# Optimization experiments

Hardware: AMD Instinct MI355X
Metric: run time of the kernel (lower is better)

Reference implementation:

```python
import math
import jax, jax.numpy as jnp
from jax import lax
import numpy as np

D_MODEL = 2048
BATCH = 1
SEQ = 8192
DEPTH = 2

F32 = jnp.float32
GRID_W = 64
CTX_LEN = 256
GROUP_W = 512
MIX_W = 4 * GROUP_W
CONV_W = GROUP_W
CONV_K = 3
DIFF_HEADS = 4
DIFF_QK_DIM = 64
DIFF_V_DIM = 2 * DIFF_QK_DIM
DIFF_QK_W = DIFF_HEADS * 2 * DIFF_QK_DIM
DIFF_V_W = DIFF_HEADS * DIFF_V_DIM
DIFF_SCALE = DIFF_QK_DIM ** -0.5
SSD_HEADS = 8
SSD_HEAD_DIM = 64
SSD_INNER = SSD_HEADS * SSD_HEAD_DIM
SSD_GROUPS = 2
SSD_STATE = 128
SSD_BC_W = SSD_GROUPS * SSD_STATE
SSD_XBC_W = SSD_INNER + 2 * SSD_BC_W
SSD_DT_W = 2 * SSD_HEADS
SSD_CONV_K = 3
SSD_CHUNK = 128
MLA_HEADS = 4
MLA_NOPE = 128
MLA_ROPE = 64
MLA_V = 128
MLA_Q_RANK = 384
MLA_KV_RANK = 256
MLA_SCALE = (MLA_NOPE + MLA_ROPE) ** -0.5
ROPE_DIM = 64
ROPE_BASE = 10000.0
Q_BLOCK = 128
D_FF = -(-8 * D_MODEL // (3 * 256)) * 256
ALPHA = (2 * DEPTH) ** 0.25
BETA = (8 * DEPTH) ** -0.25
LN_EPS = 1e-5
RMS_EPS = 1e-6
IN_SIZES = (CONV_W, CONV_W, CONV_W,
            DIFF_QK_W, DIFF_QK_W, DIFF_V_W,
            SSD_INNER, SSD_XBC_W, SSD_DT_W,
            MLA_Q_RANK, MLA_KV_RANK, MLA_ROPE)
IN_W = sum(IN_SIZES)
IN_SPLITS = tuple(int(v) for v in np.cumsum(IN_SIZES)[:-1])


def _layer_norm(x, g, b):
    xf = x.astype(F32)
    xc = xf - jnp.mean(xf, axis=-1, keepdims=True)
    var = jnp.mean(xc * xc, axis=-1, keepdims=True)
    return (xc * lax.rsqrt(var + LN_EPS) * g + b).astype(x.dtype)


def _rms(x):
    xf = x.astype(F32)
    return (xf * lax.rsqrt(jnp.mean(xf * xf, axis=-1, keepdims=True) + RMS_EPS)).astype(x.dtype)


def _dwconv_centred(x, w):
    k, ch = w.shape
    return lax.conv_general_dilated(x, w[:, None, :].astype(x.dtype), window_strides=(1,),
                                    padding=[((k - 1) // 2, k // 2)],
                                    dimension_numbers=('NWC', 'WIO', 'NWC'),
                                    feature_group_count=ch)


def _rope_2d_tables(n_tokens, dim):
    n_rows = n_tokens // GRID_W
    row = jnp.repeat(jnp.arange(n_rows, dtype=F32), GRID_W)
    col = jnp.tile(jnp.arange(GRID_W, dtype=F32), n_rows)
    axis_dim = dim // 2
    inv_freq = jnp.power(ROPE_BASE, -jnp.arange(0, axis_dim, 2, dtype=F32) / axis_dim)
    ang_r = row[:, None] * inv_freq
    ang_c = col[:, None] * inv_freq
    ang = jnp.concatenate([ang_r, ang_r, ang_c, ang_c], axis=-1)
    return jnp.cos(ang), jnp.sin(ang)


def _apply_rope_2d(x, cos, sin):
    half = x.shape[-1] // 2
    qtr = half // 2
    def rot(v):
        return jnp.concatenate([-v[..., qtr:], v[..., :qtr]], axis=-1)
    rotated = jnp.concatenate([rot(x[..., :half]), rot(x[..., half:])], axis=-1)
    return (x * cos[:, None, :] + rotated * sin[:, None, :]).astype(x.dtype)


def _to_blocks(a):
    b, s = a.shape[:2]
    return jnp.moveaxis(a.reshape((b, s // Q_BLOCK, Q_BLOCK) + a.shape[2:]), 1, 0)


def _from_blocks(a):
    a = jnp.moveaxis(a, 0, 1)
    return a.reshape((a.shape[0], a.shape[1] * a.shape[2]) + a.shape[3:])


def _flip_seq(a, reverse):
    return jnp.flip(a, axis=1) if reverse else a


def _segsum(a):
    t = a.shape[-1]
    a_rep = jnp.broadcast_to(a[..., :, None], a.shape + (t,))
    seg = jnp.cumsum(jnp.where(jnp.tril(jnp.ones((t, t), bool), -1), a_rep, 0.0), axis=-2)
    return jnp.where(jnp.tril(jnp.ones((t, t), bool)), seg, -jnp.inf)


def _ssd_chunked(x, dt, a_neg, bm, cm, init_state, need_y):
    b, l, h, p = x.shape
    n = bm.shape[-1]
    nc = l // SSD_CHUNK
    xdt = (x.astype(F32) * dt[..., None]).reshape(b, nc, SSD_CHUNK, h, p)
    bc = bm.astype(F32).reshape(b, nc, SSD_CHUNK, h, n)
    a = jnp.moveaxis((dt * a_neg).reshape(b, nc, SSD_CHUNK, h), 3, 1)
    a_cum = jnp.cumsum(a, axis=-1)
    decay_to_end = jnp.exp(a_cum[..., -1:] - a_cum)
    states = jnp.einsum('bclhn,bhcl,bclhp->bchpn', bc, decay_to_end, xdt)
    states = jnp.concatenate([init_state.astype(F32)[:, None], states], axis=1)
    chunk_decay = jnp.exp(_segsum(jnp.pad(a_cum[..., -1], ((0, 0), (0, 0), (1, 0)))))
    states = jnp.einsum('bhzc,bchpn->bzhpn', chunk_decay, states)
    final_state = states[:, -1]
    if not need_y:
        return None, final_state
    cc = cm.astype(F32).reshape(b, nc, SSD_CHUNK, h, n)
    scores = jnp.einsum('bclhn,bcshn->bhcls', cc, bc) * jnp.exp(_segsum(a))
    y_diag = jnp.einsum('bhcls,bcshp->bclhp', scores, xdt)
    y_off = jnp.einsum('bclhn,bchpn,bhcl->bclhp', cc, states[:, :-1], jnp.exp(a_cum))
    return (y_diag + y_off).reshape(b, l, h, p), final_state


def _short_conv_mixer(lat, ctx, conv_w, need_ctx):
    def mix(bg, cg, u):
        return bg * _dwconv_centred(cg * u, conv_w)
    return mix(*lat), (mix(*ctx) if need_ctx else None)


def _diff_attention(lat, ctx, cos, sin, lam_params, subln_w, layer, need_ctx):
    q_l, k_l, v_l = lat
    q_c, k_c, v_c = ctx
    bsz, n_lat = q_l.shape[:2]
    n_ctx = q_c.shape[1]
    h, d = DIFF_HEADS, DIFF_QK_DIM
    lam_init = 0.8 - 0.6 * math.exp(-0.3 * layer)
    lp = lam_params.astype(F32)
    lam = jnp.exp(jnp.sum(lp[0] * lp[1])) - jnp.exp(jnp.sum(lp[2] * lp[3])) + lam_init

    def rope(a):
        return _apply_rope_2d(a.reshape(bsz, n_lat, 2 * h, d), cos, sin).reshape(bsz, n_lat, h, 2, d)

    k_ch = k_c.reshape(bsz, n_ctx, h, 2, d)
    v_ch = v_c.reshape(bsz, n_ctx, h, DIFF_V_DIM)
    keys = jnp.concatenate([rope(k_l), k_ch], axis=1)
    vals = jnp.concatenate([v_l.reshape(bsz, n_lat, h, DIFF_V_DIM), v_ch], axis=1)

    def attend(q, kk, vv):
        s = jnp.einsum('bqhmd,bkhmd->bhmqk', q, kk).astype(F32) * DIFF_SCALE
        p = jax.nn.softmax(s, axis=-1)
        attn = p[:, :, 0] - lam * p[:, :, 1]
        o = jnp.einsum('bhqk,bkhe->bqhe', attn.astype(vv.dtype), vv)
        o = _rms(o) * subln_w * (1.0 - lam_init)
        return o.reshape(o.shape[0], o.shape[1], h * DIFF_V_DIM)

    o_l = _from_blocks(lax.map(lambda qb: attend(qb, keys, vals), _to_blocks(rope(q_l))))
    o_c = attend(q_c.reshape(bsz, n_ctx, h, 2, d), k_ch, v_ch) if need_ctx else None
    return o_l, o_c


def _ssd_mixer(lat, ctx, conv_w, conv_b, dt_bias, a_log, d_skip, norm_w, need_ctx):
    a_neg = -jnp.exp(a_log.astype(F32))
    rep = SSD_HEADS // SSD_GROUPS

    def prep(z, xbc, dt_raw):
        b_, n_ = xbc.shape[:2]
        xbc = jax.nn.silu(_dwconv_centred(xbc, conv_w) + conv_b)
        xs, bm, cm = jnp.split(xbc, (SSD_INNER, SSD_INNER + SSD_BC_W), axis=-1)
        bm = jnp.repeat(bm.reshape(b_, n_, SSD_GROUPS, SSD_STATE), rep, axis=2)
        cm = jnp.repeat(cm.reshape(b_, n_, SSD_GROUPS, SSD_STATE), rep, axis=2)
        dt = jax.nn.softplus(dt_raw.reshape(b_, n_, 2, SSD_HEADS).astype(F32) + dt_bias.astype(F32))
        return z, xs.reshape(b_, n_, SSD_HEADS, SSD_HEAD_DIM), bm, cm, dt

    z_l, x_l, b_l, c_l, dt_l = prep(*lat)
    z_c, x_c, b_c, c_c, dt_c = prep(*ctx)
    bsz = x_l.shape[0]
    dsk = d_skip.astype(F32)[:, None]
    y_l = x_l.astype(F32) * dsk
    y_c = x_c.astype(F32) * dsk if need_ctx else None
    for direction in range(2):
        rev = direction == 1
        init = jnp.zeros((bsz, SSD_HEADS, SSD_HEAD_DIM, SSD_STATE), F32)
        yc_dir, ctx_state = _ssd_chunked(_flip_seq(x_c, rev), _flip_seq(dt_c[:, :, direction], rev), a_neg[direction],
                                         _flip_seq(b_c, rev), _flip_seq(c_c, rev), init, need_ctx)
        yl_dir, _ = _ssd_chunked(_flip_seq(x_l, rev), _flip_seq(dt_l[:, :, direction], rev), a_neg[direction],
                                 _flip_seq(b_l, rev), _flip_seq(c_l, rev), ctx_state, True)
        y_l = y_l + _flip_seq(yl_dir, rev)
        if need_ctx:
            y_c = y_c + _flip_seq(yc_dir, rev)

    def gate_norm(y, z):
        b_, n_ = z.shape[:2]
        g = y.reshape(b_, n_, SSD_INNER) * jax.nn.silu(z.astype(F32))
        g = _rms(g.reshape(b_, n_, SSD_GROUPS, SSD_INNER // SSD_GROUPS)).reshape(b_, n_, SSD_INNER)
        return (g * norm_w).astype(z.dtype)

    return gate_norm(y_l, z_l), (gate_norm(y_c, z_c) if need_ctx else None)


def _mla(lat, ctx, cos, sin, q_norm_w, kv_norm_w, w_q_up, w_kv_up, need_ctx):
    h = MLA_HEADS

    def queries(cq):
        b_, n_ = cq.shape[:2]
        q = ((_rms(cq) * q_norm_w) @ w_q_up).reshape(b_, n_, h, MLA_NOPE + MLA_ROPE)
        return q[..., :MLA_NOPE], q[..., MLA_NOPE:]

    def keys_values(ckv):
        b_, n_ = ckv.shape[:2]
        kv = ((_rms(ckv) * kv_norm_w) @ w_kv_up).reshape(b_, n_, h, MLA_NOPE + MLA_V)
        return kv[..., :MLA_NOPE], kv[..., MLA_NOPE:]

    cq_l, ckv_l, kr_l = lat
    cq_c, ckv_c, kr_c = ctx
    kn_l, v_l = keys_values(ckv_l)
    kn_c, v_c = keys_values(ckv_c)
    kr_l = _apply_rope_2d(kr_l[:, :, None, :], cos, sin)[:, :, 0]
    kn = jnp.concatenate([kn_l, kn_c], axis=1)
    kr = jnp.concatenate([kr_l, kr_c], axis=1)
    vv = jnp.concatenate([v_l, v_c], axis=1)

    def attend(qn, qr, k_n, k_r, v):
        s = (jnp.einsum('bqhd,bkhd->bhqk', qn, k_n) + jnp.einsum('bqhr,bkr->bhqk', qr, k_r)).astype(F32) * MLA_SCALE
        p = jax.nn.softmax(s, axis=-1)
        o = jnp.einsum('bhqk,bkhd->bqhd', p.astype(v.dtype), v)
        return o.reshape(o.shape[0], o.shape[1], h * MLA_V)

    qn_l, qr_l = queries(cq_l)
    qr_l = _apply_rope_2d(qr_l, cos, sin)
    o_l = _from_blocks(lax.map(lambda qb: attend(qb[0], qb[1], kn, kr, vv), (_to_blocks(qn_l), _to_blocks(qr_l))))
    if need_ctx:
        qn_c, qr_c = queries(cq_c)
        o_c = attend(qn_c, qr_c, kn_c, kr_c, v_c)
    else:
        o_c = None
    return o_l, o_c


# ... rest of the reference not shown
```

## Files before the change

kernel.hip:

```cpp
#include <hip/hip_runtime.h>
#include <hip/hip_cooperative_groups.h>
#include <cstdio>
#include <cstdint>
namespace cg = cooperative_groups;

#ifndef MK_ONE_LAUNCH
#define MK_ONE_LAUNCH 1
#endif

constexpr int DM = 2048, SEQ = 8192, NCTX = 256, MROWS = SEQ + NCTX;
constexpr int INW = 5376;
constexpr int DFF = 5632;
constexpr int NPH = 23;
constexpr int C_BG = 0, C_CG = 512, C_U = 1024, C_DQ = 1536, C_DK = 2048, C_DV = 2560, C_Z = 3072, C_XBC = 3584, C_CQ = 4608, C_CKV = 4992, C_KR = 5248, C_DT = 5312;
constexpr float ALPHA_F = 1.4142135623730951f;

__device__ __forceinline__ int ltid() { int t = threadIdx.x; asm volatile("" : "+v"(t)); return t; }
__device__ __forceinline__ int lbid() { int b = blockIdx.x; asm volatile("" : "+s"(b)); return b; }

__device__ const float2 ROPE_TAB[2048] = {
  {1.000000000e+00f, 0.000000000e+00f}, {1.000000000e+00f, 0.000000000e+00f}, {1.000000000e+00f, 0.000000000e+00f}, {1.000000000e+00f, 0.000000000e+00f}, {1.000000000e+00f, 0.000000000e+00f}, {1.000000000e+00f, 0.000000000e+00f}, {1.000000000e+00f, 0.000000000e+00f}, {1.000000000e+00f, 0.000000000e+00f},
  {1.000000000e+00f, 0.000000000e+00f}, {1.000000000e+00f, 0.000000000e+00f}, {1.000000000e+00f, 0.000000000e+00f}, {1.000000000e+00f, 0.000000000e+00f}, {1.000000000e+00f, 0.000000000e+00f}, {1.000000000e+00f, 0.000000000e+00f}, {1.000000000e+00f, 0.000000000e+00f}, {1.000000000e+00f, 0.000000000e+00f},
  {5.403023059e-01f, 8.414709848e-01f}, {8.460091064e-01f, 5.331684460e-01f}, {9.504152809e-01f, 3.109835909e-01f}, {9.842302348e-01f, 1.768921847e-01f}, {9.950041651e-01f, 9.983341813e-02f}, {9.984192778e-01f, 5.620449919e-02f}, {9.995000417e-01f, 3.161750470e-02f}, {9.998418903e-01f, 1.778185709e-02f},
  {9.999500004e-01f, 9.999833111e-03f}, {9.999841887e-01f, 5.623383612e-03f}, {9.999950000e-01f, 3.162272359e-03f}, {9.999984189e-01f, 1.778278494e-03f}, {9.999995000e-01f, 9.999998808e-04f}, {9.999998419e-01f, 5.623412721e-04f}, {9.999999500e-01f, 3.162277519e-04f}, {9.999999842e-01f, 1.778279393e-04f},
// ... 253 lines not shown

namespace pg8 {
#define PG8_LAS __attribute__((address_space(3)))
typedef unsigned short bf16_t;
typedef short bf16x8 __attribute__((ext_vector_type(8)));
typedef float f32x4 __attribute__((ext_vector_type(4)));
typedef unsigned u32x4 __attribute__((ext_vector_type(4)));
constexpr int BM = 256, BK = 64, HALF = 128, HTB = HALF * BK * 2  , STAGE_BYTES = 8 * HTB, NXCD = 8, WGM = 8;

__host__ __device__ __forceinline__ int lds_byte(int r, int c) { const int st = (r >> 4) * 2 + (c >> 5), rr = r & 15, cc = c & 31, ob = rr * 64 + cc * 2; return st * 1024 + (ob ^ (((ob >> 9) & 1) << 5)); }
__host__ __device__ __forceinline__ void stage_rc(int b, int& R, int& C) { const int st = b / 1024, sb = b % 1024, swz = sb ^ (((sb >> 9) & 1) << 5); R = (st >> 1) * 16 + swz / 64; C = (st & 1) * 32 + (swz % 64) / 2; }
__host__ __device__ __forceinline__ int perm32(int rho) { const int n = rho >> 4, i = rho & 15; return 8 * (i >> 2) + 4 * n + (i & 3); }

struct Unit { int pm, pn, ko, ks; };
struct Gemm { const bf16_t* A; const bf16_t* Bt; int M, N, K, ld; };

struct StaticOrder {
    int nM, nN, nwg, G, c;
    __host__ __device__ void init(int M, int N, int G_, int c_) { nM = M / BM; nN = N / BM; nwg = nM * nN; G = G_; c = c_; }
    __host__ __device__ bool next(int i, Unit& u) const {
        const int L = i * G + c; if (L >= nwg) return false;
        int wgid = L; { const int q = nwg / NXCD, r = nwg % NXCD, xcd = wgid % NXCD, off = wgid / NXCD; wgid = (xcd < r ? xcd * (q + 1) : r * (q + 1) + (xcd - r) * q) + off; }
        const int nig = WGM * nN, gid = wgid / nig, fm = gid * WGM, gsz = (nM - fm) < WGM ? (nM - fm) : WGM;
        u.pm = fm + ((wgid % nig) % gsz); u.pn = (wgid % nig) / gsz; u.ko = 0; u.ks = 0; return true;
    }
    __device__ __forceinline__ void a_ready(const Unit&) const {}
    __device__ __forceinline__ void done(const Unit&) const {}
};

struct SplitKOrder {
    int nN, nS, kchunk, G, c;
    __host__ __device__ void init(int N, int nS_, int kchunk_, int G_, int c_) { nN = N / BM; nS = nS_; kchunk = kchunk_; G = G_; c = c_; }
    __host__ __device__ bool next(int i, Unit& u) const { const int L = i * G + c; if (L >= nN * nS) return false; u.pm = 0; u.pn = L % nN; u.ks = L / nN; u.ko = u.ks * kchunk; return true; }
    __device__ __forceinline__ void a_ready(const Unit&) const {}
    __device__ __forceinline__ void done(const Unit&) const {}
};
__device__ __forceinline__ unsigned cvt_pk_bf16(float lo, float hi) { unsigned r; asm volatile("v_cvt_pk_bf16_f32 %0, %1, %2" : "=v"(r) : "v"(lo), "v"(hi)); return r; }
typedef float f32x2 __attribute__((ext_vector_type(2)));
typedef unsigned u32x2 __attribute__((ext_vector_type(2)));
typedef float f32x2 __attribute__((ext_vector_type(2)));
template <int MODE> struct EpiBf16R {
    static constexpr bool PERM = false, AFTER_DRAIN = false;
    bf16_t* O; bf16_t* O2; const f32x2* rope;
    __device__ __forceinline__ void operator()(const f32x4 (&acc)[2][2][4][2], const Unit& u, int wr, int wc, int fr, int fq) const {
        asm volatile("" : "+v"(fr), "+v"(fq));
#pragma unroll
        for (int bj = 0; bj < 2; ++bj) {
            const int cg0 = u.pn * BM + bj * HALF + wc * 32;
            bool dorope = false; int axis = 0; bf16_t* base = O; int ldc = 0, dcol = 0;
            if (MODE == 0) { dorope = (cg0 >= 1536 && cg0 < 2560) || (cg0 >= 5248 && cg0 < 5312); axis = (cg0 >> 5) & 1; ldc = 5376; dcol = cg0; }
            else if (MODE == 1) { const int w = cg0 % 192; dorope = w >= 128; axis = ((w - 128) >> 5) & 1; ldc = 768; dcol = cg0; }
            else { if (bj == 0) { base = O; ldc = 768; dcol = u.pn * 192 + wc * 32; } else { base = O2; ldc = 512; dcol = u.pn * 128 + wc * 32; } }
            dorope = dorope && (u.pm < 32);
#pragma unroll
            for (int ai = 0; ai < 2; ++ai)
#pragma unroll
                for (int m = 0; m < 4; ++m) {
                    const int row = u.pm * BM + ai * HALF + wr * 64 + m * 16 + fr;
                    f32x4 v0 = acc[ai][bj][m][0], v1 = acc[ai][bj][m][1];
                    if (dorope) {
                        const int pos = axis ? (row & 63) : (row >> 6);
                        const f32x2* rp = rope + pos * 16 + 4 * fq;
                        f32x4 o0, o1;
#pragma unroll
                        for (int i = 0; i < 4; ++i) { const f32x2 cs = rp[i]; o0[i] = v0[i] * cs.x - v1[i] * cs.y; o1[i] = v1[i] * cs.x + v0[i] * cs.y; }
                        v0 = o0; v1 = o1;
                    }
                    bf16_t* p = base + (size_t)row * ldc + dcol + 4 * fq;
                    u32x2 w0, w1; w0.x = cvt_pk_bf16(v0[0], v0[1]); w0.y = cvt_pk_bf16(v0[2], v0[3]); w1.x = cvt_pk_bf16(v1[0], v1[1]); w1.y = cvt_pk_bf16(v1[2], v1[3]);
                    *(u32x2*)p = w0; *(u32x2*)(p + 16) = w1;
                }
        }
    }
};
struct EpiResid {
    static constexpr bool PERM = false, AFTER_DRAIN = false;
    const float* xres; float* out; const float* gate_lat; const float* gate_ctx;
    __device__ __forceinline__ void operator()(const f32x4 (&acc)[2][2][4][2], const Unit& u, int wr, int wc, int fr, int fq) const {
        asm volatile("" : "+v"(fr), "+v"(fq));
        const int col0 = u.pn * BM + wc * 32 + 4 * fq;
        const float* gate = (u.pm >= 32) ? gate_ctx : gate_lat;
#pragma unroll
        for (int bj = 0; bj < 2; ++bj)
#pragma unroll
            for (int n = 0; n < 2; ++n) {
                const f32x4 gv = *(const f32x4*)(gate + col0 + bj * HALF + n * 16);
#pragma unroll
                for (int ai = 0; ai < 2; ++ai)
#pragma unroll
                    for (int m = 0; m < 4; ++m) {
                        const size_t off = (size_t)(u.pm * BM + ai * HALF + wr * 64 + m * 16 + fr) * 2048 + col0 + bj * HALF + n * 16;
                        const f32x4 xr = *(const f32x4*)(xres + off);
                        *(f32x4*)(out + off) = xr * 1.4142135623730951f + gv * acc[ai][bj][m][n];
                    }
            }
    }
};
struct EpiSwiglu {
    static constexpr bool PERM = true, AFTER_DRAIN = false;
    bf16_t* O;
    __device__ __forceinline__ void operator()(const f32x4 (&acc)[2][2][4][2], const Unit& u, int wr, int wc, int fr, int fq) const {
        asm volatile("" : "+v"(fr), "+v"(fq));
        const int col0 = u.pn * HALF + wc * 32 + 8 * fq;
#pragma unroll
        for (int ai = 0; ai < 2; ++ai)
#pragma unroll
            for (int m = 0; m < 4; ++m) {
                const int row = u.pm * BM + ai * HALF + wr * 64 + m * 16 + fr;
                float a[8];
#pragma unroll
                for (int n = 0; n < 2; ++n)
#pragma unroll
                    for (int i = 0; i < 4; ++i) { const float g = acc[ai][0][m][n][i], up = acc[ai][1][m][n][i]; a[n * 4 + i] = g / (1.0f + __expf(-g)) * up; }
                u32x4 w; w.x = cvt_pk_bf16(a[0], a[1]); w.y = cvt_pk_bf16(a[2], a[3]); w.z = cvt_pk_bf16(a[4], a[5]); w.w = cvt_pk_bf16(a[6], a[7]);
                *(u32x4*)(O + (size_t)row * 5632 + col0) = w;
            }
    }
};

struct EpiPart {
// ... 104 lines not shown
            PG8_BAR; PG8_WAIT_L(0); PG8_MMA(1, 0, At, B0); PG8_BAR; PG8_SCHED;
            PG8_STAGE(PG8_SB(1, 1), b3 + hstep, voffB);
            PG8_WAIT_V(6); PG8_BAR; PG8_MMA(1, 1, At, B1); PG8_BAR;
            }
        }
        if constexpr (ALIGN_EPI) { if (wr == 0) PG8_BAR; }
        if constexpr (!Epi::AFTER_DRAIN) { E(acc, cur, wr, wc, fr, fq); S.done(cur); }
        if (!has_next) break;
#pragma unroll
        for (int a = 0; a < 2; ++a)
#pragma unroll
            for (int b = 0; b < 2; ++b)
#pragma unroll
                for (int m = 0; m < 4; ++m)
#pragma unroll
                    for (int n = 0; n < 2; ++n) acc[a][b][m][n] = (f32x4){0.f, 0.f, 0.f, 0.f};
        cur = nxt; cA = nA; cB = nB; ++ui;
        if constexpr (ALIGN_EPI) { if (wr == 1) PG8_BAR; }
    }
    PG8_WAIT_V(0);
    if constexpr (!ALIGN_EPI) { if (wr == 0) PG8_BAR; }
    PG8_BAR;
    if constexpr (Epi::AFTER_DRAIN) { E.fused(acc, cur, wr, wc, fr, fq, lds, wid, lane); S.done(cur); }
#undef PG8_SA
#undef PG8_SB
#undef PG8_STAGE
#undef PG8_LDA
#undef PG8_LDB
#undef PG8_MMA
#undef PG8_WAIT_V
#undef PG8_WAIT_L
#undef PG8_BAR
#undef PG8_SCHED
}
}
namespace att {
typedef unsigned short bf16_t;
using bf16x8 = __attribute__((ext_vector_type(8))) short;
using s16x4  = __attribute__((ext_vector_type(4))) short;
using f32x16 = __attribute__((ext_vector_type(16))) float;
using u32x4  = __attribute__((ext_vector_type(4))) unsigned;
constexpr int NW = 8, QBLK = 32, KVBLK = 64, DV = 128;
constexpr float THR = 8.f;
#define SBAR() __builtin_amdgcn_sched_barrier(0)
__device__ __forceinline__ int crow(int r, int hi) { return (r & 3) + 8 * (r >> 2) + 4 * hi; }
__device__ __forceinline__ unsigned cvtpk(float lo, float hi) { unsigned r; asm volatile("v_cvt_pk_bf16_f32 %0, %1, %2" : "=v"(r) : "v"(lo), "v"(hi)); return r; }
template <int DQK> struct Cfg {
    static constexpr float SCALE = (DQK == 64) ? 0.125f : 0.07216878364870322f;
    static constexpr int KROWB = DQK * 2, SHM_K = KVBLK * DQK * 2, SHM_V = KVBLK * DV * 2, NP = DQK / 64, ND0 = DQK / 16;
    static constexpr int NQR = (DQK == 192) ? 12 : ND0;
    static constexpr int SHM_Q = (ND0 - NQR) * 16 * 2 * 256;
    static constexpr int SHM = 2 * SHM_V + 2 * SHM_K + NW * 64 * 4 + SHM_Q;
};
template <int DQK> __device__ __forceinline__ void partialSM(f32x16& p0, f32x16& p1, float& m_reg, float& mn, float& alpha) {
  constexpr float SCALE = Cfg<DQK>::SCALE; constexpr float C = SCALE * 1.4426950408889634f;
  float pmax = p0[0];
#pragma unroll
  for (int r = 1; r < 16; ++r) pmax = fmaxf(pmax, p0[r]);
#pragma unroll
  for (int r = 0; r < 16; ++r) pmax = fmaxf(pmax, p1[r]);
  { auto rr = __builtin_amdgcn_permlane32_swap(__float_as_uint(pmax), __float_as_uint(pmax), false, false);
    pmax = fmaxf(__uint_as_float(rr[0]), __uint_as_float(rr[1])); }
  if (__builtin_expect(__all(pmax - m_reg <= THR / SCALE), 1)) { mn = m_reg; alpha = 1.f; }
  else { mn = fmaxf(m_reg, pmax); alpha = __builtin_amdgcn_exp2f((m_reg - mn) * C); m_reg = mn; }
  float mnC = -mn * C;
#pragma unroll
  for (int r = 0; r < 16; ++r) p0[r] = fmaf(p0[r], C, mnC);
#pragma unroll
  for (int r = 0; r < 16; ++r) p1[r] = fmaf(p1[r], C, mnC);
#pragma unroll
  for (int r = 0; r < 16; ++r) p0[r] = __builtin_amdgcn_exp2f(p0[r]);
}
__device__ __forceinline__ void finishSM(f32x16& p0, f32x16& p1, float alpha, float& l_reg, bf16x8& pa0, bf16x8& pa1, bf16x8& pa2, bf16x8& pa3) {
#pragma unroll
  for (int r = 0; r < 16; ++r) p1[r] = __builtin_amdgcn_exp2f(p1[r]);
  float ps = 0;
#pragma unroll
  for (int r = 0; r < 16; ++r) ps += p0[r];
#pragma unroll
  for (int r = 0; r < 16; ++r) ps += p1[r];
  { auto rr = __builtin_amdgcn_permlane32_swap(__float_as_uint(ps), __float_as_uint(ps), false, false);
    ps = __uint_as_float(rr[0]) + __uint_as_float(rr[1]); }
  l_reg = l_reg * alpha + ps;
#define PK4(P, BASE, OUT) do { unsigned a0 = cvtpk(P[BASE + 0], P[BASE + 1]), a1 = cvtpk(P[BASE + 2], P[BASE + 3]);   \
    unsigned b0 = cvtpk(P[BASE + 4], P[BASE + 5]), b1 = cvtpk(P[BASE + 6], P[BASE + 7]);                              \
    auto r0 = __builtin_amdgcn_permlane32_swap(a0, b0, false, false); auto r1 = __builtin_amdgcn_permlane32_swap(a1, b1, false, false); \
    u32x4 w = {r0[0], r1[0], r0[1], r1[1]}; OUT = *reinterpret_cast<bf16x8*>(&w); } while (0)
  PK4(p0, 0, pa0); PK4(p0, 8, pa1); PK4(p1, 0, pa2); PK4(p1, 8, pa3);
#undef PK4
}
template <int DQK> __device__ __forceinline__ int kswz(int row, int colB) { return row * (DQK * 2) + (colB ^ ((row & 7) << 4)); }
template <int DQK> __device__ __forceinline__ void qkt(f32x16& p0, f32x16& p1, const char* Ks, const bf16x8* qr, const char* Qs, const int* kb, const int* qb, int r32, int hi) {
  constexpr int NQR = Cfg<DQK>::NQR; constexpr int KROWB = DQK * 2;
  p0 = f32x16{}; p1 = f32x16{};
#pragma unroll
  for (int g = 0; g < DQK / 64; ++g)
#pragma unroll
    for (int dd = 0; dd < 4; ++dd) { const int d0 = g * 4 + dd;
      bf16x8 b0 = *reinterpret_cast<const bf16x8*>(Ks + kb[dd] + g * 128);
      bf16x8 b1 = *reinterpret_cast<const bf16x8*>(Ks + kb[dd] + g * 128 + 32 * KROWB);
      bf16x8 q;
      if (d0 < NQR) q = qr[d0 < NQR ? d0 : 0]; else q = *reinterpret_cast<const bf16x8*>(Qs + qb[dd] + (g - NQR / 4) * 32768);
      p0 = __builtin_amdgcn_mfma_f32_32x32x16_bf16(b0, q, p0, 0, 0, 0);
      p1 = __builtin_amdgcn_mfma_f32_32x32x16_bf16(b1, q, p1, 0, 0, 0); }
}
__device__ __forceinline__ int v_st(int k, int c) { const int kk = (k & ~0xC) | ((k & 4) << 1) | ((k & 8) >> 1); return ((kk >> 3) * 4 + (c >> 5)) * 512 + ((kk & 7) * 32 + (c & 31)) * 2; }
__device__ __forceinline__ int v_rd_base(int lane) { return ((lane & 3) << 3) | (((lane >> 2) & 3) << 6) | (((lane >> 4) & 1) << 5) | (((lane >> 5) & 1) << 8); }
constexpr int v_rd_off(int d0, int ks, int half) { return d0 * 512 + ks * 4096 + half * 2048; }
template <int OFF> __device__ __forceinline__ s16x4 tr_read(int vb) {
  s16x4 r; asm volatile("ds_read_b64_tr_b16 %0, %1 offset:%2" : "=&v"(r) : "v"(vb), "i"(OFF) : "memory"); return r;
}
template <int D0> __device__ __forceinline__ void pv_one(f32x16& od, int vb, bf16x8 pa0, bf16x8 pa1, bf16x8 pa2, bf16x8 pa3) {
  const s16x4 l0 = tr_read<v_rd_off(D0, 0, 0)>(vb), h0 = tr_read<v_rd_off(D0, 0, 1)>(vb), l1 = tr_read<v_rd_off(D0, 1, 0)>(vb), h1 = tr_read<v_rd_off(D0, 1, 1)>(vb);
  const s16x4 l2 = tr_read<v_rd_off(D0, 2, 0)>(vb), h2 = tr_read<v_rd_off(D0, 2, 1)>(vb), l3 = tr_read<v_rd_off(D0, 3, 0)>(vb), h3 = tr_read<v_rd_off(D0, 3, 1)>(vb);
  asm volatile("s_waitcnt lgkmcnt(0)" ::: "memory"); SBAR();
#define PK(L, H) (bf16x8){L[0], L[1], L[2], L[3], H[0], H[1], H[2], H[3]}
  od = __builtin_amdgcn_mfma_f32_32x32x16_bf16(pa0, PK(l0, h0), od, 0, 0, 0);
  od = __builtin_amdgcn_mfma_f32_32x32x16_bf16(pa1, PK(l1, h1), od, 0, 0, 0);
  od = __builtin_amdgcn_mfma_f32_32x32x16_bf16(pa2, PK(l2, h2), od, 0, 0, 0);
  od = __builtin_amdgcn_mfma_f32_32x32x16_bf16(pa3, PK(l3, h3), od, 0, 0, 0);
#undef PK
}
__device__ __forceinline__ void pv_d0(f32x16* o, int vb, bf16x8 pa0, bf16x8 pa1, bf16x8 pa2, bf16x8 pa3) {
  pv_one<0>(o[0], vb, pa0, pa1, pa2, pa3); pv_one<1>(o[1], vb, pa0, pa1, pa2, pa3); pv_one<2>(o[2], vb, pa0, pa1, pa2, pa3); pv_one<3>(o[3], vb, pa0, pa1, pa2, pa3);
}
template <int DQK, bool OUT_BF16, int ldq, int ldk, int ldv, int ldo>
__device__ __forceinline__ void attn_dense_body(const bf16_t* __restrict__ Qb, const bf16_t* __restrict__ Kh, const bf16_t* __restrict__ Vh,
                                                float* __restrict__ Of, bf16_t* __restrict__ Ob, int seq, char* lds) {
  using C_ = Cfg<DQK>;
  constexpr int SHM_V = C_::SHM_V, SHM_K = C_::SHM_K, NP = C_::NP, ND0 = C_::ND0, NQR = C_::NQR;
  const int tid = ltid(), wid = tid >> 6, lane = tid & 63, r32 = lane & 31, hi = lane >> 5;
  char* V_lds = lds; char* K_lds = lds + 2 * SHM_V;
  float* ws = (float*)(lds + 2 * SHM_V + 2 * SHM_K) + wid * 64; float* li_l = ws; float* al_l = ws + 32;
  char* Q_lds = lds + 2 * SHM_V + 2 * SHM_K + NW * 64 * 4; const int qrow = wid * QBLK + r32;
  int kb[4], qb[4];
#pragma unroll
  for (int dd = 0; dd < 4; ++dd) { const int t = (dd * 32 + hi * 16) ^ ((r32 & 7) << 4); kb[dd] = r32 * (DQK * 2) + t; qb[dd] = qrow * 128 + t; }
  float m_reg = -1e30f, l_reg = 0; f32x16 o[4] = {}; bf16x8 qr[NQR];
  const bf16_t* Qw = Qb + (size_t)(wid * QBLK + r32) * ldq + hi * 8;
#pragma unroll
  for (int d0 = 0; d0 < NQR; ++d0) qr[d0] = *reinterpret_cast<const bf16x8*>(Qw + d0 * 16);
#pragma unroll
  for (int d0 = NQR; d0 < ND0; ++d0) *reinterpret_cast<bf16x8*>(Q_lds + qb[(d0 - NQR) & 3] + ((d0 - NQR) >> 2) * 32768) = *reinterpret_cast<const bf16x8*>(Qw + d0 * 16);
  const int sr = tid >> 4, sc = (tid & 15) * 8, vst0 = v_st(sr, sc), vst1 = v_st(32 + sr, sc);
  const int kr_ = tid >> 3, kc_ = (tid & 7) * 8;
  const int vb0 = (int)(uintptr_t)V_lds + v_rd_base(lane);
  bf16x8 vs0, vs1, ks[NP];
#define SLOAD(k0) do { vs0 = *reinterpret_cast<const bf16x8*>(&Vh[(size_t)((k0) + sr) * ldv + sc]); vs1 = *reinterpret_cast<const bf16x8*>(&Vh[(size_t)((k0) + 32 + sr) * ldv + sc]); \
    _Pragma("unroll") for (int i_ = 0; i_ < NP; ++i_) ks[i_] = *reinterpret_cast<const bf16x8*>(&Kh[(size_t)((k0) + kr_) * ldk + kc_ + 64 * i_]); } while (0)
#define SWRITE(b) do { *(bf16x8*)(V_lds + (b) * SHM_V + vst0) = vs0; *(bf16x8*)(V_lds + (b) * SHM_V + vst1) = vs1; \
    _Pragma("unroll") for (int i_ = 0; i_ < NP; ++i_) *(bf16x8*)(K_lds + (b) * SHM_K + kswz<DQK>(kr_, (kc_ + 64 * i_) * 2)) = ks[i_]; } while (0)
#define RESC(a) do { if (__any((a) < 1.f)) { if (hi == 0) al_l[r32] = (a); asm volatile("s_waitcnt lgkmcnt(0)" ::: "memory"); \
    _Pragma("unroll") for (int d = 0; d < 4; ++d) _Pragma("unroll") for (int r = 0; r < 16; ++r) o[d][r] *= al_l[crow(r, hi)]; } } while (0)
  const int NT = seq / KVBLK; bf16x8 pa0, pa1, pa2, pa3;
  if constexpr (DQK == 192) {
    f32x16 pA0, pA1; float mnA, alA;
    SLOAD(0); SWRITE(0); __syncthreads();
    for (int j = 0; j < NT; ++j) {
      const int buf = j & 1;
      if (j + 1 < NT) SLOAD((j + 1) * KVBLK);
      SBAR(); qkt<DQK>(pA0, pA1, K_lds + buf * SHM_K, qr, Q_lds, kb, qb, r32, hi);
      partialSM<DQK>(pA0, pA1, m_reg, mnA, alA);
      RESC(alA);
      finishSM(pA0, pA1, alA, l_reg, pa0, pa1, pa2, pa3); SBAR();
      pv_d0(o, vb0 + buf * (int)SHM_V, pa0, pa1, pa2, pa3);
      if (j + 1 < NT) SWRITE(buf ^ 1);
      __syncthreads();
    }
  } else {
  f32x16 pA0, pA1, pB0, pB1; float mnA, mnB, alA, alB;
  SLOAD(0); SWRITE(0); __syncthreads();
  qkt<DQK>(pA0, pA1, K_lds, qr, Q_lds, kb, qb, r32, hi); partialSM<DQK>(pA0, pA1, m_reg, mnA, alA);
  SLOAD(KVBLK);
  SWRITE(1); __syncthreads();
  for (int j = 1; j + 1 < NT; j += 2) {
    SBAR(); qkt<DQK>(pB0, pB1, K_lds + SHM_K, qr, Q_lds, kb, qb, r32, hi);
    finishSM(pA0, pA1, alA, l_reg, pa0, pa1, pa2, pa3); SBAR();
    SLOAD((j + 1) * KVBLK); SBAR();
    pv_d0(o, vb0, pa0, pa1, pa2, pa3); partialSM<DQK>(pB0, pB1, m_reg, mnB, alB);
    __syncthreads(); SWRITE(0);
    RESC(alB); __syncthreads();
    SBAR(); qkt<DQK>(pA0, pA1, K_lds, qr, Q_lds, kb, qb, r32, hi);
    finishSM(pB0, pB1, alB, l_reg, pa0, pa1, pa2, pa3); SBAR();
    SLOAD((j + 2) * KVBLK); SBAR();
    pv_d0(o, vb0 + (int)SHM_V, pa0, pa1, pa2, pa3); partialSM<DQK>(pA0, pA1, m_reg, mnA, alA);
    __syncthreads(); SWRITE(1);
    RESC(alA); __syncthreads();
  }
  SBAR(); qkt<DQK>(pB0, pB1, K_lds + SHM_K, qr, Q_lds, kb, qb, r32, hi);
  finishSM(pA0, pA1, alA, l_reg, pa0, pa1, pa2, pa3); SBAR();
  pv_d0(o, vb0, pa0, pa1, pa2, pa3); partialSM<DQK>(pB0, pB1, m_reg, mnB, alB);
  __syncthreads(); RESC(alB);
  finishSM(pB0, pB1, alB, l_reg, pa0, pa1, pa2, pa3); SBAR();
  pv_d0(o, vb0 + (int)SHM_V, pa0, pa1, pa2, pa3);
  }
  if (hi == 0) li_l[r32] = l_reg; asm volatile("s_waitcnt lgkmcnt(0)" ::: "memory");
  float rli[16];
#pragma unroll
  for (int r = 0; r < 16; ++r) rli[r] = __builtin_amdgcn_rcpf(li_l[crow(r, hi)]);
#pragma unroll
  for (int r = 0; r < 16; ++r) { const int orow = wid * QBLK + crow(r, hi);
#pragma unroll
    for (int d0 = 0; d0 < 4; ++d0) { const float v = o[d0][r] * rli[r];
      if (OUT_BF16) { const unsigned u = __float_as_uint(v); Ob[(size_t)orow * ldo + d0 * 32 + r32] = (bf16_t)((u + 0x7fffu + ((u >> 16) & 1u)) >> 16); }
      else Of[(size_t)orow * ldo + d0 * 32 + r32] = v; } }
  __syncthreads();
#undef SLOAD
#undef SWRITE
#undef RESC
}
#undef SBAR
}

#define LAS __attribute__((address_space(3)))
#ifndef PH_MASK
#define PH_MASK 0xffffffffu
#endif
#define PHON(id) ((PH_MASK >> (id)) & 1u)
#ifndef PROBE_MASK
#define PROBE_MASK 0u
#endif
#define PRB(id) ((PROBE_MASK >> (id)) & 1u)
typedef unsigned short bf16_t;
typedef unsigned v4u __attribute__((ext_vector_type(4)));
typedef unsigned v2u __attribute__((ext_vector_type(2)));
typedef float f32x4 __attribute__((ext_vector_type(4)));
typedef float f32x2 __attribute__((ext_vector_type(2)));
typedef short bf16x8 __attribute__((ext_vector_type(8)));
constexpr int NWAVES = 8, NTHR = 512;
constexpr int LDS_BYTES = 155648;
constexpr size_t MiB = 1u << 20;
constexpr size_t WS_CTL = 0, CTL_BYTES = 32768, WS_ROPE = 64 * 1024, WS_MOD = 128 * 1024, WS_MODP = 1 * MiB;
constexpr size_t WS_W0 = 4 * MiB, W_LAYER = 97 * MiB, WO_IN = 0, WO_Q = 21 * MiB, WO_KV = 22 * MiB, WO_OUT = 23 * MiB, WO_F1 = 31 * MiB, WO_F2 = 75 * MiB;
constexpr size_t WS_H = 198 * MiB, WS_P = 231 * MiB, WS_XBC = 318 * MiB, WS_ACT = 231 * MiB, WS_DT = 335 * MiB, WS_CQN = 336 * MiB, WS_CKVN = 343 * MiB;
constexpr size_t WS_QMLA = 348 * MiB, WS_KMLA = 361 * MiB, WS_VMLA = 374 * MiB, WS_ODIFF = 383 * MiB, WS_S = 416 * MiB, WS_R = 449 * MiB, WS_ATOT = 466 * MiB;
constexpr size_t WS_CAT = 467 * MiB, WS_PRE = 500 * MiB, WS_XA = 566 * MiB, WS_X1 = 632 * MiB, WS_PART = 698 * MiB, WS_END = 720 * MiB;

__device__ __forceinline__ float bf2f(bf16_t v) { return __uint_as_float((unsigned)v << 16); }
__device__ __forceinline__ unsigned f2bf(float f) { unsigned u = __float_as_uint(f); return (u + 0x7fffu + ((u >> 16) & 1u)) >> 16; }
__device__ __forceinline__ unsigned pk2(float lo, float hi) { return f2bf(lo) | (f2bf(hi) << 16); }
__device__ __forceinline__ void unpack8(v4u w, float* f) {
#pragma unroll
    for (int i = 0; i < 4; ++i) { f[2 * i] = __uint_as_float(w[i] << 16); f[2 * i + 1] = __uint_as_float(w[i] & 0xffff0000u); }
}
// ... 645 lines not shown
```

Baseline: 3.338 ms.

## Fold softmax scale into Q projection and max subtraction into MFMA accumulator

The Q-projection epilogue now premultiplies the differential-attention and MLA query columns by softmax_scale·log2(e) before the bf16 store. This lets the attention kernel drop the per-element FMA that scaled scores and subtracted the running max. The running max is carried as a negated accumulator seed for the first QK^T MFMA, so scores come out already shifted and feed straight into exp2. Risks are extra bf16 rounding of the pre-scaled Q, and correctness depends on the column ranges being scaled matching exactly those used as queries.

```diff
diff --git a/kernel.hip b/kernel.hip
--- a/kernel.hip
+++ b/kernel.hip
@@ -329,6 +329,7 @@
             else if (MODE == 1) { const int w = cg0 % 192; dorope = w >= 128; axis = ((w - 128) >> 5) & 1; ldc = 768; dcol = cg0; }
             else { if (bj == 0) { base = O; ldc = 768; dcol = u.pn * 192 + wc * 32; } else { base = O2; ldc = 512; dcol = u.pn * 128 + wc * 32; } }
             dorope = dorope && (u.pm < 32);
+            const float qscale = (MODE == 0) ? ((cg0 >= 1536 && cg0 < 2048) ? 0.125f * 1.4426950408889634f : 1.0f) : (MODE == 1 ? 0.07216878364870322f * 1.4426950408889634f : 1.0f);
 #pragma unroll
             for (int ai = 0; ai < 2; ++ai)
 #pragma unroll
@@ -343,6 +344,7 @@
                         for (int i = 0; i < 4; ++i) { const f32x2 cs = rp[i]; o0[i] = v0[i] * cs.x - v1[i] * cs.y; o1[i] = v1[i] * cs.x + v0[i] * cs.y; }
                         v0 = o0; v1 = o1;
                     }
+                    if (qscale != 1.0f) { v0 = v0 * qscale; v1 = v1 * qscale; }
                     bf16_t* p = base + (size_t)row * ldc + dcol + 4 * fq;
                     u32x2 w0, w1; w0.x = cvt_pk_bf16(v0[0], v0[1]); w0.y = cvt_pk_bf16(v0[2], v0[3]); w1.x = cvt_pk_bf16(v1[0], v1[1]); w1.y = cvt_pk_bf16(v1[2], v1[3]);
                     *(u32x2*)p = w0; *(u32x2*)(p + 16) = w1;
@@ -553,8 +555,8 @@
     static constexpr int SHM_Q = (ND0 - NQR) * 16 * 2 * 256;
     static constexpr int SHM = 2 * SHM_V + 2 * SHM_K + NW * 64 * 4 + SHM_Q;
 };
-template <int DQK> __device__ __forceinline__ void partialSM(f32x16& p0, f32x16& p1, float& m_reg, float& mn, float& alpha) {
-  constexpr float SCALE = Cfg<DQK>::SCALE; constexpr float C = SCALE * 1.4426950408889634f;
+constexpr float THRL = THR * 1.4426950408889634f;
+template <bool FIRST> __device__ __forceinline__ void partialSM(f32x16& p0, f32x16& p1, float& mhat, f32x16& negm, float& alpha) {
   float pmax = p0[0];
 #pragma unroll
   for (int r = 1; r < 16; ++r) pmax = fmaxf(pmax, p0[r]);
@@ -562,13 +564,13 @@
   for (int r = 0; r < 16; ++r) pmax = fmaxf(pmax, p1[r]);
   { auto rr = __builtin_amdgcn_permlane32_swap(__float_as_uint(pmax), __float_as_uint(pmax), false, false);
     pmax = fmaxf(__uint_as_float(rr[0]), __uint_as_float(rr[1])); }
-  if (__builtin_expect(__all(pmax - m_reg <= THR / SCALE), 1)) { mn = m_reg; alpha = 1.f; }
-  else { mn = fmaxf(m_reg, pmax); alpha = __builtin_amdgcn_exp2f((m_reg - mn) * C); m_reg = mn; }
-  float mnC = -mn * C;
-#pragma unroll
-  for (int r = 0; r < 16; ++r) p0[r] = fmaf(p0[r], C, mnC);
-#pragma unroll
-  for (int r = 0; r < 16; ++r) p1[r] = fmaf(p1[r], C, mnC);
+  if (!FIRST && __builtin_expect(__all(pmax <= THRL), 1)) { alpha = 1.f; }
+  else { const float dl = FIRST ? pmax : fmaxf(pmax, 0.f); mhat += dl;
+#pragma unroll
+    for (int r = 0; r < 16; ++r) { p0[r] -= dl; p1[r] -= dl; }
+#pragma unroll
+    for (int r = 0; r < 16; ++r) negm[r] = -mhat;
+    alpha = FIRST ? 1.f : __builtin_amdgcn_exp2f(-dl); }
 #pragma unroll
   for (int r = 0; r < 16; ++r) p0[r] = __builtin_amdgcn_exp2f(p0[r]);
 }
@@ -591,9 +593,8 @@
 #undef PK4
 }
 template <int DQK> __device__ __forceinline__ int kswz(int row, int colB) { return row * (DQK * 2) + (colB ^ ((row & 7) << 4)); }
-template <int DQK> __device__ __forceinline__ void qkt(f32x16& p0, f32x16& p1, const char* Ks, const bf16x8* qr, const char* Qs, const int* kb, const int* qb, int r32, int hi) {
+template <int DQK> __device__ __forceinline__ void qkt(f32x16& p0, f32x16& p1, const char* Ks, const bf16x8* qr, const char* Qs, const int* kb, const int* qb, int r32, int hi, const f32x16& negm) {
   constexpr int NQR = Cfg<DQK>::NQR; constexpr int KROWB = DQK * 2;
-  p0 = f32x16{}; p1 = f32x16{};
 #pragma unroll
   for (int g = 0; g < DQK / 64; ++g)
 #pragma unroll
@@ -602,8 +603,8 @@
       bf16x8 b1 = *reinterpret_cast<const bf16x8*>(Ks + kb[dd] + g * 128 + 32 * KROWB);
       bf16x8 q;
       if (d0 < NQR) q = qr[d0 < NQR ? d0 : 0]; else q = *reinterpret_cast<const bf16x8*>(Qs + qb[dd] + (g - NQR / 4) * 32768);
-      p0 = __builtin_amdgcn_mfma_f32_32x32x16_bf16(b0, q, p0, 0, 0, 0);
-      p1 = __builtin_amdgcn_mfma_f32_32x32x16_bf16(b1, q, p1, 0, 0, 0); }
+      if (d0 == 0) { p0 = __builtin_amdgcn_mfma_f32_32x32x16_bf16(b0, q, negm, 0, 0, 0); p1 = __builtin_amdgcn_mfma_f32_32x32x16_bf16(b1, q, negm, 0, 0, 0); }
+      else { p0 = __builtin_amdgcn_mfma_f32_32x32x16_bf16(b0, q, p0, 0, 0, 0); p1 = __builtin_amdgcn_mfma_f32_32x32x16_bf16(b1, q, p1, 0, 0, 0); } }
 }
 __device__ __forceinline__ int v_st(int k, int c) { const int kk = (k & ~0xC) | ((k & 4) << 1) | ((k & 8) >> 1); return ((kk >> 3) * 4 + (c >> 5)) * 512 + ((kk & 7) * 32 + (c & 31)) * 2; }
 __device__ __forceinline__ int v_rd_base(int lane) { return ((lane & 3) << 3) | (((lane >> 2) & 3) << 6) | (((lane >> 4) & 1) << 5) | (((lane >> 5) & 1) << 8); }
@@ -637,7 +638,7 @@
   int kb[4], qb[4];
 #pragma unroll
   for (int dd = 0; dd < 4; ++dd) { const int t = (dd * 32 + hi * 16) ^ ((r32 & 7) << 4); kb[dd] = r32 * (DQK * 2) + t; qb[dd] = qrow * 128 + t; }
-  float m_reg = -1e30f, l_reg = 0; f32x16 o[4] = {}; bf16x8 qr[NQR];
+  float m_reg = 0.f, l_reg = 0; f32x16 o[4] = {}; bf16x8 qr[NQR]; f32x16 negm = {}; asm volatile("" : "+v"(negm));
   const bf16_t* Qw = Qb + (size_t)(wid * QBLK + r32) * ldq + hi * 8;
 #pragma unroll
   for (int d0 = 0; d0 < NQR; ++d0) qr[d0] = *reinterpret_cast<const bf16x8*>(Qw + d0 * 16);
@@ -660,8 +661,8 @@
     for (int j = 0; j < NT; ++j) {
       const int buf = j & 1;
       if (j + 1 < NT) SLOAD((j + 1) * KVBLK);
-      SBAR(); qkt<DQK>(pA0, pA1, K_lds + buf * SHM_K, qr, Q_lds, kb, qb, r32, hi);
-      partialSM<DQK>(pA0, pA1, m_reg, mnA, alA);
+      SBAR(); qkt<DQK>(pA0, pA1, K_lds + buf * SHM_K, qr, Q_lds, kb, qb, r32, hi, negm);
+      if (j == 0) partialSM<true>(pA0, pA1, m_reg, negm, alA); else partialSM<false>(pA0, pA1, m_reg, negm, alA);
       RESC(alA);
       finishSM(pA0, pA1, alA, l_reg, pa0, pa1, pa2, pa3); SBAR();
       pv_d0(o, vb0 + buf * (int)SHM_V, pa0, pa1, pa2, pa3);
@@ -671,26 +672,26 @@
   } else {
   f32x16 pA0, pA1, pB0, pB1; float mnA, mnB, alA, alB;
   SLOAD(0); SWRITE(0); __syncthreads();
-  qkt<DQK>(pA0, pA1, K_lds, qr, Q_lds, kb, qb, r32, hi); partialSM<DQK>(pA0, pA1, m_reg, mnA, alA);
+  qkt<DQK>(pA0, pA1, K_lds, qr, Q_lds, kb, qb, r32, hi, negm); partialSM<true>(pA0, pA1, m_reg, negm, alA);
   SLOAD(KVBLK);
   SWRITE(1); __syncthreads();
   for (int j = 1; j + 1 < NT; j += 2) {
-    SBAR(); qkt<DQK>(pB0, pB1, K_lds + SHM_K, qr, Q_lds, kb, qb, r32, hi);
+    SBAR(); qkt<DQK>(pB0, pB1, K_lds + SHM_K, qr, Q_lds, kb, qb, r32, hi, negm);
     finishSM(pA0, pA1, alA, l_reg, pa0, pa1, pa2, pa3); SBAR();
     SLOAD((j + 1) * KVBLK); SBAR();
-    pv_d0(o, vb0, pa0, pa1, pa2, pa3); partialSM<DQK>(pB0, pB1, m_reg, mnB, alB);
+    pv_d0(o, vb0, pa0, pa1, pa2, pa3); partialSM<false>(pB0, pB1, m_reg, negm, alB);
     __syncthreads(); SWRITE(0);
     RESC(alB); __syncthreads();
-    SBAR(); qkt<DQK>(pA0, pA1, K_lds, qr, Q_lds, kb, qb, r32, hi);
+    SBAR(); qkt<DQK>(pA0, pA1, K_lds, qr, Q_lds, kb, qb, r32, hi, negm);
     finishSM(pB0, pB1, alB, l_reg, pa0, pa1, pa2, pa3); SBAR();
     SLOAD((j + 2) * KVBLK); SBAR();
-    pv_d0(o, vb0 + (int)SHM_V, pa0, pa1, pa2, pa3); partialSM<DQK>(pA0, pA1, m_reg, mnA, alA);
+    pv_d0(o, vb0 + (int)SHM_V, pa0, pa1, pa2, pa3); partialSM<false>(pA0, pA1, m_reg, negm, alA);
     __syncthreads(); SWRITE(1);
     RESC(alA); __syncthreads();
   }
-  SBAR(); qkt<DQK>(pB0, pB1, K_lds + SHM_K, qr, Q_lds, kb, qb, r32, hi);
+  SBAR(); qkt<DQK>(pB0, pB1, K_lds + SHM_K, qr, Q_lds, kb, qb, r32, hi, negm);
   finishSM(pA0, pA1, alA, l_reg, pa0, pa1, pa2, pa3); SBAR();
-  pv_d0(o, vb0, pa0, pa1, pa2, pa3); partialSM<DQK>(pB0, pB1, m_reg, mnB, alB);
+  pv_d0(o, vb0, pa0, pa1, pa2, pa3); partialSM<false>(pB0, pB1, m_reg, negm, alB);
   __syncthreads(); RESC(alB);
   finishSM(pB0, pB1, alB, l_reg, pa0, pa1, pa2, pa3); SBAR();
   pv_d0(o, vb0 + (int)SHM_V, pa0, pa1, pa2, pa3);
```

Measured after the change: 3.289 ms. No clear change (-1.5%).
